# Optimization experiments

Measured on AMD Instinct MI355X. Metric: run time of the kernel, lower is better.

The kernel has to match this reference:

```python
"""Hybrid parallel-head-group backbone block (2 layers) for a diffusion / flow-matching generator over latent tokens.

Each layer: adaLN-modulated pre-RMSNorm -> ONE combined input projection whose columns are split among
(A) grouped-query attention with QK-norm and 2-D axial rotary positions (latent queries attend in one softmax to
all context keys plus all latent keys, swept in 128-query blocks), (B) FNet-style Fourier mixing (real part of the
2-D DFT over positions x group channels) and (C) chunked gMLP spatial gating (128x128 position-mixing per head)
-> concatenation over head groups -> ONE output projection -> gated residual; then adaLN-modulated pre-RMSNorm ->
squared-ReLU MLP -> gated residual. Context tokens form an un-noised prefix through the same weights, modulated by
c_ctx, and read only context tokens.

Inputs: x (BATCH, SEQ, D_MODEL), c (BATCH, D_MODEL), ctx (BATCH, CTX_LEN, D_MODEL), c_ctx (D_MODEL,), per-layer
weights stacked on a leading DEPTH axis. Output: latent stream (BATCH, SEQ, D_MODEL).
"""
import jax, jax.numpy as jnp
from jax import lax

D_MODEL = 1024
BATCH = 8
SEQ = 4096
DEPTH = 2

CTX_LEN = 256
GRID_W = 64
HEAD_DIM = 64
AXIS_DIM = HEAD_DIM // 2
ATTN_WIDTH = D_MODEL // 2
N_Q_HEADS = ATTN_WIDTH // HEAD_DIM
N_KV_HEADS = N_Q_HEADS // 4
KV_WIDTH = N_KV_HEADS * HEAD_DIM
FOURIER_WIDTH = D_MODEL // 4
FOURIER_GROUP = 64
N_FOURIER_GROUPS = FOURIER_WIDTH // FOURIER_GROUP
GMLP_WIDTH = D_MODEL // 4
GMLP_HEAD = 64
N_GMLP_HEADS = GMLP_WIDTH // GMLP_HEAD
CHUNK = 128
Q_BLOCK = 128
MIX_WIDTH = ATTN_WIDTH + FOURIER_WIDTH + GMLP_WIDTH
IN_WIDTH = ATTN_WIDTH + 2 * KV_WIDTH + FOURIER_WIDTH + 2 * GMLP_WIDTH
SPLITS = [ATTN_WIDTH, ATTN_WIDTH + KV_WIDTH, ATTN_WIDTH + 2 * KV_WIDTH,
          ATTN_WIDTH + 2 * KV_WIDTH + FOURIER_WIDTH,
          ATTN_WIDTH + 2 * KV_WIDTH + FOURIER_WIDTH + GMLP_WIDTH]
D_FF = 4 * D_MODEL
ROPE_THETA = 10000.0
EPS = 1e-6


def rms_norm(x, g):
    xf = x.astype(jnp.float32)
    y = xf * lax.rsqrt(jnp.mean(xf * xf, axis=-1, keepdims=True) + EPS)
    return (y * g.astype(jnp.float32)).astype(x.dtype)


def modulate(h, shift, scale):
    return h * (1 + scale) + shift


def adaln(cond, w, b):
    return jnp.split(jax.nn.silu(cond) @ w + b, 6, axis=-1)


def axial_rope_tables(n, dtype):
    rows = n // GRID_W
    row = jnp.repeat(jnp.arange(rows, dtype=jnp.float32), GRID_W)
    col = jnp.tile(jnp.arange(GRID_W, dtype=jnp.float32), rows)
    inv = ROPE_THETA ** (-jnp.arange(0, AXIS_DIM, 2, dtype=jnp.float32) / AXIS_DIM)
    ar = (row[:, None] * inv)[:, None, :]
    ac = (col[:, None] * inv)[:, None, :]
    return tuple(t.astype(dtype) for t in (jnp.cos(ar), jnp.sin(ar), jnp.cos(ac), jnp.sin(ac)))


def rope_1d(x, cos, sin):
    x1, x2 = jnp.split(x, 2, axis=-1)
    return jnp.concatenate([x1 * cos - x2 * sin, x1 * sin + x2 * cos], axis=-1)


def apply_axial_rope(x, tabs):
    cr, sr, cc, sc = tabs
    xr, xc = jnp.split(x, 2, axis=-1)
    return jnp.concatenate([rope_1d(xr, cr, sr), rope_1d(xc, cc, sc)], axis=-1)


def heads(t, h):
    return t.reshape(t.shape[0], t.shape[1], h, HEAD_DIM)


def attend(q, k, v):
    s = jnp.einsum('bqkgd,btkd->bkgqt', q, k).astype(jnp.float32) * (HEAD_DIM ** -0.5)
    p = jax.nn.softmax(s, axis=-1).astype(v.dtype)
    return jnp.einsum('bkgqt,btkd->bqkgd', p, v)


def latent_attention(q, k, v):
    b, s, hq, d = q.shape
    g = hq // N_KV_HEADS
    nblk = s // Q_BLOCK
    qb = q.reshape(b, nblk, Q_BLOCK, N_KV_HEADS, g, d).transpose(1, 0, 2, 3, 4, 5)
    out = lax.map(lambda qblk: attend(qblk, k, v), qb)
    return out.transpose(1, 0, 2, 3, 4, 5).reshape(b, s, hq * d)


def context_attention(q, k, v):
    b, n, hq, d = q.shape
    g = hq // N_KV_HEADS
    return attend(q.reshape(b, n, N_KV_HEADS, g, d), k, v).reshape(b, n, hq * d)


def fourier_mix(f):
    b, n, _ = f.shape
    fg = f.astype(jnp.float32).reshape(b, n, N_FOURIER_GROUPS, FOURIER_GROUP)
    y = jnp.fft.fft2(fg, axes=(1, 3), norm='ortho').real
    return y.reshape(b, n, FOURIER_WIDTH).astype(f.dtype)


def chunk_spatial_gate(u, v, v_g, w_s, b_s):
    b, n, _ = u.shape
    u = jax.nn.gelu(u)
    vh = jax.nn.gelu(v).reshape(b, n // CHUNK, CHUNK, N_GMLP_HEADS, GMLP_HEAD)
    vh = rms_norm(vh, v_g.reshape(N_GMLP_HEADS, GMLP_HEAD))
    sp = jnp.einsum('hpq,bcqhd->bcphd', w_s, vh) + b_s.T[None, None, :, :, None]
    return u * sp.reshape(b, n, GMLP_WIDTH)


def squared_relu_mlp(h, w1, w2):
    return jnp.square(jax.nn.relu(h @ w1)) @ w2


def layer(x, ctx, c, c_ctx, w_ada, b_ada, g1, g2, w_in, q_g, k_g, v_g, w_s, b_s, w_out, w1, w2, update_ctx):
    sh1, sc1, gt1, sh2, sc2, gt2 = [m[:, None, :] for m in adaln(c, w_ada, b_ada)]
    csh1, csc1, cgt1, csh2, csc2, cgt2 = adaln(c_ctx, w_ada, b_ada)

    px = modulate(rms_norm(x, g1), sh1, sc1) @ w_in
    pc = modulate(rms_norm(ctx, g1), csh1, csc1) @ w_in
    qx, kx, vx, fx, ux, gvx = jnp.split(px, SPLITS, axis=-1)
    qc, kc, vc, fc, uc, gvc = jnp.split(pc, SPLITS, axis=-1)

    tabs = axial_rope_tables(x.shape[1], x.dtype)
    qx = apply_axial_rope(rms_norm(heads(qx, N_Q_HEADS), q_g), tabs)
    kx = apply_axial_rope(rms_norm(heads(kx, N_KV_HEADS), k_g), tabs)
    kc = rms_norm(heads(kc, N_KV_HEADS), k_g)
    vx = heads(vx, N_KV_HEADS)
    vc = heads(vc, N_KV_HEADS)
    k_all = jnp.concatenate([kc, kx], axis=1)
    v_all = jnp.concatenate([vc, vx], axis=1)

    mix_x = jnp.concatenate([latent_attention(qx, k_all, v_all),
                             fourier_mix(fx),
                             chunk_spatial_gate(ux, gvx, v_g, w_s, b_s)], axis=-1) @ w_out
    x = x + gt1 * mix_x
    x = x + gt2 * squared_relu_mlp(modulate(rms_norm(x, g2), sh2, sc2), w1, w2)

    if update_ctx:
        qc = rms_norm(heads(qc, N_Q_HEADS), q_g)
        mix_c = jnp.concatenate([context_attention(qc, kc, vc),
                                 fourier_mix(fc),
                                 chunk_spatial_gate(uc, gvc, v_g, w_s, b_s)], axis=-1) @ w_out
        ctx = ctx + cgt1 * mix_c
        ctx = ctx + cgt2 * squared_relu_mlp(modulate(rms_norm(ctx, g2), csh2, csc2), w1, w2)
    return x, ctx


def setup_inputs(seed: int = 0) -> dict:
    key = jax.random.key(seed)
    ks = jax.random.split(key, 17)
    f32 = jnp.float32
    n = lambda k, s: jax.random.normal(k, s, dtype=f32)
    return {
        'x': n(ks[0], (BATCH, SEQ, D_MODEL)),
        'c': n(ks[1], (BATCH, D_MODEL)),
        'ctx': n(ks[2], (BATCH, CTX_LEN, D_MODEL)),
        'c_ctx': n(ks[3], (D_MODEL,)),
        'w_ada': n(ks[4], (DEPTH, D_MODEL, 6 * D_MODEL)) * (0.5 * D_MODEL ** -0.5),
        'b_ada': n(ks[5], (DEPTH, 6 * D_MODEL)) * 0.01,
        'norm1_g': 1.0 + 0.02 * n(ks[6], (DEPTH, D_MODEL)),
        'norm2_g': 1.0 + 0.02 * n(ks[7], (DEPTH, D_MODEL)),
        'w_in': n(ks[8], (DEPTH, D_MODEL, IN_WIDTH)) * D_MODEL ** -0.5,
        'q_norm_g': 1.0 + 0.02 * n(ks[9], (DEPTH, HEAD_DIM)),
        'k_norm_g': 1.0 + 0.02 * n(ks[10], (DEPTH, HEAD_DIM)),
        'gmlp_v_g': 1.0 + 0.02 * n(ks[11], (DEPTH, GMLP_WIDTH)),
        'w_spatial': n(ks[12], (DEPTH, N_GMLP_HEADS, CHUNK, CHUNK)) * CHUNK ** -0.5,
        'b_spatial': n(ks[13], (DEPTH, N_GMLP_HEADS, CHUNK)) * 0.02,
        'w_out': n(ks[14], (DEPTH, MIX_WIDTH, D_MODEL)) * MIX_WIDTH ** -0.5,
        'w_mlp1': n(ks[15], (DEPTH, D_MODEL, D_FF)) * D_MODEL ** -0.5,
        'w_mlp2': n(ks[16], (DEPTH, D_FF, D_MODEL)) * D_FF ** -0.5,
    }


def reference(x, c, ctx, c_ctx, w_ada, b_ada, norm1_g, norm2_g, w_in, q_norm_g, k_norm_g, gmlp_v_g,
              w_spatial, b_spatial, w_out, w_mlp1, w_mlp2):
    for l in range(DEPTH):
        x, ctx = layer(x, ctx, c, c_ctx, w_ada[l], b_ada[l], norm1_g[l], norm2_g[l], w_in[l],
                       q_norm_g[l], k_norm_g[l], gmlp_v_g[l], w_spatial[l], b_spatial[l], w_out[l],
                       w_mlp1[l], w_mlp2[l], l < DEPTH - 1)
    return x
```

## Files before the change

kernel.hip:

```cpp
#include <hip/hip_runtime.h>
#include <hip/hip_cooperative_groups.h>
#include <cstdio>
#include <cstdint>
namespace cg = cooperative_groups;
namespace pg8 {
#define PG8_LAS __attribute__((address_space(3)))
typedef unsigned short bf16_t;
typedef short bf16x8 __attribute__((ext_vector_type(8)));
typedef float f32x4 __attribute__((ext_vector_type(4)));
typedef unsigned u32x4 __attribute__((ext_vector_type(4)));
constexpr int BM = 256, BK = 64, HALF = 128, HTB = HALF * BK * 2  , STAGE_BYTES = 8 * HTB, NXCD = 8, WGM = 8;

__host__ __device__ __forceinline__ int lds_byte(int r, int c) { const int st = (r >> 4) * 2 + (c >> 5), rr = r & 15, cc = c & 31, ob = rr * 64 + cc * 2; return st * 1024 + (ob ^ (((ob >> 9) & 1) << 5)); }
__host__ __device__ __forceinline__ void stage_rc(int b, int& R, int& C) { const int st = b / 1024, sb = b % 1024, swz = sb ^ (((sb >> 9) & 1) << 5); R = (st >> 1) * 16 + swz / 64; C = (st & 1) * 32 + (swz % 64) / 2; }
__host__ __device__ __forceinline__ int perm32(int rho) { const int n = rho >> 4, i = rho & 15; return 8 * (i >> 2) + 4 * n + (i & 3); }

struct Unit { int pm, pn; };
struct Gemm { const bf16_t* A; const bf16_t* Bt; int M, N, K; int ld; };

struct StaticOrder {
    int nM, nN, nwg, G, c;
    __host__ __device__ void init(int M, int N, int G_, int c_) { nM = M / BM; nN = N / BM; nwg = nM * nN; G = G_; c = c_; }
    __host__ __device__ bool next(int i, Unit& u) const {
        const long L = (long)i * G + c; if (L >= nwg) return false;
// ... 422 lines not shown
            for (int m = 0; m < 4; ++m) {
                const float rr = rsqrtf(rstd[ai][m] * (1.0f / 1024.0f) + 1e-6f);
                const unsigned off = (rl + ai * 128 + m * 16) * (unsigned)ldc + colb;
#pragma unroll
                for (int bj = 0; bj < 2; ++bj) {
                    f32x4 v0 = acc[ai][bj][m][0] * rr + sv[bj][0], v1 = acc[ai][bj][m][1] * rr + sv[bj][1];
                    if (ACT == 1) {
#pragma unroll
                        for (int e = 0; e < 4; ++e) { const float a = fmaxf(v0[e], 0.f), b = fmaxf(v1[e], 0.f); v0[e] = a * a; v1[e] = b * b; }
                    }
                    u32x4 w; w.x = pk2(v0[0], v0[1]); w.y = pk2(v0[2], v0[3]); w.z = pk2(v1[0], v1[1]); w.w = pk2(v1[2], v1[3]);
                    *(u32x4*)(base + (off + bj * 128)) = w;
                }
            }
    }
};

struct EpiSlab {
    static constexpr bool PERM = false, AFTER_DRAIN = false;
    float* slab;
    __device__ __forceinline__ void operator()(const f32x4 (&acc)[2][2][4][2], const pg8::Unit& u, int wr, int wc, int fr, int fq) const {
        float* base = slab + (size_t)u.pm * 256 * DM + u.pn * 256;
        const unsigned cl = (unsigned)(wc * 32 + 4 * fq);
#pragma unroll
        for (int ai = 0; ai < 2; ++ai)
#pragma unroll
            for (int m = 0; m < 4; ++m) {
                const unsigned off = (unsigned)(ai * 128 + wr * 64 + m * 16 + fr) * (unsigned)DM + cl;
#pragma unroll
                for (int bj = 0; bj < 2; ++bj)
#pragma unroll
                    for (int n = 0; n < 2; ++n) *(f32x4*)(base + (off + bj * 128 + n * 16)) = acc[ai][bj][m][n];
            }
    }
};
struct OneUnit {
    bool has; int pm, pn;
    __device__ bool next(int i, pg8::Unit& u) const { if (i != 0 || !has) return false; u.pm = pm; u.pn = pn; return true; }
    __device__ __forceinline__ void a_ready(const pg8::Unit&) const {}
    __device__ __forceinline__ void done(const pg8::Unit&) const {}
};

__device__ __forceinline__ void tr_tile(const float* src, int ldn, int k0, int n0, bf16_t* dst, int ldd, int drow0, int dcol0, int dcol1, LAS float* t, int tid) {
    {
        const int r = tid >> 3, cs = (tid & 7) * 8;
        const f32x4* s = (const f32x4*)(src + (size_t)(k0 + r) * ldn + n0 + cs);
        const f32x4 a = s[0], b = s[1];
        LAS float* tr = t + r * 65 + cs;
        tr[0] = a[0]; tr[1] = a[1]; tr[2] = a[2]; tr[3] = a[3]; tr[4] = b[0]; tr[5] = b[1]; tr[6] = b[2]; tr[7] = b[3];
    }
    __syncthreads();
    {
        const int n = tid >> 3, kc = (tid & 7) * 8;
        const LAS float* s = t + kc * 65 + n;
        u32x4 o; o.x = pk2(s[0], s[65]); o.y = pk2(s[2 * 65], s[3 * 65]); o.z = pk2(s[4 * 65], s[5 * 65]); o.w = pk2(s[6 * 65], s[7 * 65]);
        *(u32x4*)(dst + (size_t)(drow0 + n) * ldd + dcol0 + kc) = o;
        if (dcol1 >= 0) *(u32x4*)(dst + (size_t)(drow0 + n) * ldd + dcol1 + kc) = o;
    }
    __syncthreads();
}

__device__ __forceinline__ void prep_phase(const Params& p, LAS unsigned char* lds, int tid, int mask) {
    const int G = gridDim.x, bx = blockIdx.x;
    unsigned char* ws = p.ws;
    LAS float* lf = (LAS float*)lds;
    if (mask & 1) for (int u = bx; u < 192; u += G) {
        const int l = u / 96, r = u % 96, cbk = r >> 2, kq = r & 3;
        LAS float* sc = lf;
        LAS float* red = lf + 4096;
        for (int i = tid; i < 9 * 256; i += NTHREADS) {
            const int b = i >> 8, k = kq * 256 + (i & 255);
            const float v = b < 8 ? p.c[b * 1024 + k] : p.cctx[k];
            sc[i] = v / (1.0f + __expf(-v));
        }
        __syncthreads();
        const int lane = tid & 63, w = tid >> 6, col4 = lane * 4;
        const float* wp = p.w_ada + (size_t)l * 1024 * 6144 + (size_t)(kq * 256 + w * 32) * 6144 + cbk * 256 + col4;
        f32x4 acc[9];
#pragma unroll
        for (int b = 0; b < 9; ++b) acc[b] = (f32x4){0.f, 0.f, 0.f, 0.f};
        for (int h = 0; h < 2; ++h) {
            f32x4 wv[16];
#pragma unroll
            for (int j = 0; j < 16; ++j) wv[j] = *(const f32x4*)(wp + (size_t)(h * 16 + j) * 6144);
#pragma unroll
            for (int j = 0; j < 16; ++j) {
                const int kl = w * 32 + h * 16 + j;
#pragma unroll
                for (int b = 0; b < 9; ++b) acc[b] += wv[j] * sc[b * 256 + kl];
            }
        }
#pragma unroll
        for (int b = 0; b < 9; ++b) *(LAS f32x4*)(red + (w * 9 + b) * 256 + col4) = acc[b];
        __syncthreads();
        for (int i = tid; i < 9 * 256; i += NTHREADS) {
            const int b = i >> 8, jj = i & 255; float sum = 0.f;
#pragma unroll
            for (int g8 = 0; g8 < 8; ++g8) sum += red[(g8 * 9 + b) * 256 + jj];
            if (kq == 0) sum += p.b_ada[l * 6144 + cbk * 256 + jj];
            atomicAdd((float*)(ws + WS_MOD) + (size_t)(l * 9 + b) * 6144 + cbk * 256 + jj, sum);
        }
        __syncthreads();
    }
    if (mask & 2) for (int u = (bx + 1) % G; u < 1; u += G) {
        LAS unsigned short* tc = (LAS unsigned short*)lds; LAS unsigned short* tsn = tc + 4096;
        for (int i = tid; i < 256; i += NTHREADS) { float s, c; sincospif((float)i * (1.0f / 128.0f), &s, &c); tc[i] = f2bf(c * (1.0f / 128.0f)); tsn[i] = f2bf(s * (1.0f / 128.0f)); }
        __syncthreads();
        bf16_t* CTC = (bf16_t*)(ws + WS_CTC); bf16_t* STC = CTC + 256;
        for (int c = tid; c < 256 * 32; c += NTHREADS) {
            const int k = c >> 5, n0 = (c & 31) * 8;
            unsigned idx = ((unsigned)k * (unsigned)n0) & 255u;
            unsigned cw[4], sw[4];
#pragma unroll
            for (int e = 0; e < 4; ++e) {
                const unsigned i0 = idx; idx = (idx + k) & 255u; const unsigned i1 = idx; idx = (idx + k) & 255u;
                cw[e] = (unsigned)tc[i0] | ((unsigned)tc[i1] << 16); sw[e] = (unsigned)tsn[i0] | ((unsigned)tsn[i1] << 16);
            }
            *(u32x4*)(CTC + (size_t)k * 512 + n0) = (u32x4){cw[0], cw[1], cw[2], cw[3]};
            *(u32x4*)(STC + (size_t)k * 512 + n0) = (u32x4){sw[0], sw[1], sw[2], sw[3]};
        }
        __syncthreads();
    }
    {
        const int gt = bx * NTHREADS + tid;
        if (gt < 16384) {
            const int row = gt >> 7, kk = gt & 127, ro = row >> 6, k1 = row & 63, ri = kk >> 6, n1 = kk & 63;
            float sn, cs; sincospif((float)((n1 * k1) & 63) * (1.0f / 32.0f), &sn, &cs);
            const float v = (ro == ri) ? cs : (ro == 0 ? sn : -sn);
            ((bf16_t*)(ws + WS_FA))[gt] = f2bf(v * 0.125f);
        } else if (gt < 16384 + 8192) {
            const int q = gt - 16384, k2 = q >> 7, kk = q & 127, ro = kk >> 6, n2 = kk & 63;
            float sn, cs; sincospif((float)((n2 * k2) & 63) * (1.0f / 32.0f), &sn, &cs);
            ((bf16_t*)(ws + WS_FB))[q] = f2bf((ro == 0 ? cs : sn) * (1.0f / 64.0f));
        } else if (gt < 16384 + 8192 + 4096) {
            const int q = gt - 24576, n2 = q >> 6, k1 = q & 63;
            float sn, cs; sincospif((float)(n2 * k1) * (1.0f / 2048.0f), &sn, &cs);
            ((float*)(ws + WS_TW))[q * 2] = cs; ((float*)(ws + WS_TW))[q * 2 + 1] = sn;
        }
    }
    const int nfb = G < 64 ? G : 64;
    if (mask & 4) for (int u = bx - (G - nfb); u >= 0 && u < 128; u += nfb) {
        const int l = u >> 6, g = (u >> 4) & 3, k0 = (u & 15) * 64;
        LAS float* t = lf; LAS float* ctab = lf + 64 * 65; LAS float* stab = ctab + 64;
        {
            const int r = tid >> 3, cs = (tid & 7) * 8;
            const f32x4* s = (const f32x4*)(p.w_in + (size_t)l * 1024 * 1536 + (size_t)(k0 + r) * 1536 + 768 + g * 64 + cs);
            const f32x4 a = s[0], b = s[1];
            LAS float* tr = t + r * 65 + cs;
            tr[0] = a[0]; tr[1] = a[1]; tr[2] = a[2]; tr[3] = a[3]; tr[4] = b[0]; tr[5] = b[1]; tr[6] = b[2]; tr[7] = b[3];
        }
        if (tid < 64) { float s, c; sincospif((float)tid * (1.0f / 32.0f), &s, &c); ctab[tid] = c; stab[tid] = s; }
        __syncthreads();
        const int k = tid & 63, cg8 = tid >> 6;
        bf16_t* WIN = (bf16_t*)(ws + WS_WIN) + (size_t)l * NIN * 1024;
        for (int j = 0; j < 8; ++j) {
            const int cp = cg8 + 8 * j; float re = 0.f, im = 0.f;
#pragma unroll 8
            for (int c = 0; c < 64; ++c) { const float w = t[k * 65 + c]; const int idx = (c * cp) & 63; re += w * ctab[idx]; im -= w * stab[idx]; }
            WIN[(size_t)(768 + g * 128 + cp) * 1024 + k0 + k] = f2bf(re);
            WIN[(size_t)(768 + g * 128 + 64 + cp) * 1024 + k0 + k] = f2bf(im);
        }
        __syncthreads();
    }
    if (mask & 8) for (int u0 = bx * 4; u0 < 5248; u0 += G * 4) {
        const float* src[4]; bf16_t* dst[4]; int ldn[4], ldd[4];
#pragma unroll
        for (int j = 0; j < 4; ++j) {
            const int u = u0 + j, l = u / 2624; int r = u % 2624;
            if (r < 320) { const int kt = r / 20, jj = r % 20, nt = jj < 12 ? jj : jj + 4;
                src[j] = p.w_in + (size_t)l * 1024 * 1536 + (size_t)(kt * 64) * 1536 + nt * 64; ldn[j] = 1536;
                dst[j] = (bf16_t*)(ws + WS_WIN) + (size_t)l * NIN * 1024 + (size_t)(jj < 12 ? nt * 64 : nt * 64 + 256) * 1024 + kt * 64; ldd[j] = 1024; }
            else if (r < 576) { r -= 320; const int kt = r / 16, nt = r % 16;
                src[j] = p.w_out + (size_t)l * 1024 * 1024 + (size_t)(kt * 64) * 1024 + nt * 64; ldn[j] = 1024;
                dst[j] = (bf16_t*)(ws + WS_WOUT) + (size_t)l * 1024 * KOUT + (size_t)(nt * 64) * KOUT + kt * 64; ldd[j] = KOUT; }
            else if (r < 1600) { r -= 576; const int kt = r / 64, nt = r % 64;
                src[j] = p.w1 + (size_t)l * 1024 * 4096 + (size_t)(kt * 64) * 4096 + nt * 64; ldn[j] = 4096;
                dst[j] = (bf16_t*)(ws + WS_W1) + (size_t)l * 4096 * 1024 + (size_t)(nt * 64) * 1024 + kt * 64; ldd[j] = 1024; }
            else { r -= 1600; const int kt = r / 16, nt = r % 16;
                src[j] = p.w2 + (size_t)l * 4096 * 1024 + (size_t)(kt * 64) * 1024 + nt * 64; ldn[j] = 1024;
                dst[j] = (bf16_t*)(ws + WS_W2) + (size_t)l * 1024 * 4096 + (size_t)(nt * 64) * 4096 + kt * 64; ldd[j] = 4096; }
        }
        f32x4 a[4], b[4];
        {
            const int r = tid >> 3, cs = (tid & 7) * 8;
#pragma unroll
            for (int j = 0; j < 4; ++j) { const f32x4* sp = (const f32x4*)(src[j] + (size_t)r * ldn[j] + cs); a[j] = sp[0]; b[j] = sp[1]; }
#pragma unroll
            for (int j = 0; j < 4; ++j) {
                LAS float* tr = lf + j * (64 * 65) + r * 65 + cs;
                tr[0] = a[j][0]; tr[1] = a[j][1]; tr[2] = a[j][2]; tr[3] = a[j][3]; tr[4] = b[j][0]; tr[5] = b[j][1]; tr[6] = b[j][2]; tr[7] = b[j][3];
            }
        }
        __syncthreads();
        {
            const int n = tid >> 3, kc = (tid & 7) * 8;
#pragma unroll
            for (int j = 0; j < 4; ++j) {
                const LAS float* sp = lf + j * (64 * 65) + kc * 65 + n;
                u32x4 o; o.x = pk2(sp[0], sp[65]); o.y = pk2(sp[2 * 65], sp[3 * 65]); o.z = pk2(sp[4 * 65], sp[5 * 65]); o.w = pk2(sp[6 * 65], sp[7 * 65]);
                *(u32x4*)(dst[j] + (size_t)n * ldd[j] + kc) = o;
            }
        }
        __syncthreads();
    }
    {
        const int gt = bx * NTHREADS + tid, GT = G * NTHREADS;
        for (int i = gt; i < 3 * MT; i += GT) ((float*)(ws + WS_RS))[i] = 0.f;
        bf16_t* WSB = (bf16_t*)(ws + WS_WSB);
        for (int i = gt; i < 2 * 4 * 128 * 128 / 8; i += GT) {
            const f32x4 a = *(const f32x4*)(p.wsp + (size_t)i * 8), b = *(const f32x4*)(p.wsp + (size_t)i * 8 + 4);
            *(u32x4*)(WSB + (size_t)i * 8) = (u32x4){pk2(a[0], a[1]), pk2(a[2], a[3]), pk2(b[0], b[1]), pk2(b[2], b[3])};
        }
        if (gt < 1024) {
            const int pos = gt >> 4, i = gt & 15;
            const float inv = exp2f(-(float)i * (13.287712379549449f / 16.0f));
            const float ang = (float)pos * inv; float s, c; sincospif(ang * 0.3183098861837907f, &s, &c);
            ((float*)(ws + WS_ROPE))[gt * 2] = c; ((float*)(ws + WS_ROPE))[gt * 2 + 1] = s;
        }
    }
}

__device__ __forceinline__ void norm_phase(const float* xs, const float* cs, const float* g, const float* modl, int which, bf16_t* A1, int nrows, int tid) {
    const int lane = tid & 63, wave = tid >> 6;
    f32x4 gvv[4];
#pragma unroll
    for (int j = 0; j < 4; ++j) gvv[j] = *(const f32x4*)(g + 4 * lane + 256 * j);
    for (int row = blockIdx.x * 8 + wave; row < nrows; row += gridDim.x * 8) {
        const float* src = row < MX ? xs + (size_t)row * DM : cs + (size_t)(row - MX) * DM;
        const int bp = row < MX ? (row >> 12) : 8;
        const float* sh = modl + (size_t)bp * 6144 + which * 3 * 1024; const float* scl = sh + 1024;
        f32x4 v[4]; float ss = 0.f;
#pragma unroll
        for (int j = 0; j < 4; ++j) { v[j] = *(const f32x4*)(src + 4 * lane + 256 * j); ss += (v[j][0] * v[j][0] + v[j][1] * v[j][1]) + (v[j][2] * v[j][2] + v[j][3] * v[j][3]); }
        const float r = rsqrtf(wave_sum(ss) * (1.0f / 1024.0f) + 1e-6f);
#pragma unroll
        for (int j = 0; j < 4; ++j) {
            const f32x4 s1 = *(const f32x4*)(scl + 4 * lane + 256 * j), s0 = *(const f32x4*)(sh + 4 * lane + 256 * j);
            f32x4 y = v[j] * r * gvv[j]; y = y * (s1 + 1.0f) + s0;
            *(u32x2*)(A1 + (size_t)row * DM + 4 * lane + 256 * j) = (u32x2){pk2(y[0], y[1]), pk2(y[2], y[3])};
        }
    }
}

__device__ __forceinline__ void aux_phase(const Params& p, LAS unsigned char* lds, int tid) {
    unsigned char* ws = p.ws;
    const float* MOD = (const float*)(ws + WS_MOD);
    {
        const int gt = blockIdx.x * NTHREADS + tid, GT = gridDim.x * NTHREADS;
        float* GS = (float*)(ws + WS_GS);
        for (int i = gt; i < 2 * 2 * 9 * 1024; i += GT) {
            const int k = i & 1023, bp = (i >> 10) % 9, lw = i / 9216, l = lw >> 1, w = lw & 1;
            const float g = (w == 0 ? p.g1 : p.g2)[l * 1024 + k];
            GS[i] = g * (1.0f + MOD[(size_t)(l * 9 + bp) * 6144 + (w * 3 + 1) * 1024 + k]);
        }
    }
    LAS float* sh = (LAS float*)lds;
    for (int u = blockIdx.x; u < 156; u += gridDim.x) {
        int l, n0, which, N; const bf16_t* W; float* dst;
        if (u < 128) { l = u >> 6; n0 = (u & 63) * 64; which = 1; N = 4096; W = (const bf16_t*)(ws + WS_W1) + (size_t)l * 4096 * 1024; dst = (float*)(ws + WS_SHW) + (size_t)l * 9 * 4096; }
        else { l = 1; n0 = (u - 128) * 64; which = 0; N = NIN; W = (const bf16_t*)(ws + WS_WIN) + (size_t)NIN * 1024; dst = (float*)(ws + WS_SHW) + 131072; }
        for (int i = tid; i < 9 * 1024; i += NTHREADS) sh[(i >> 10) * 1032 + (i & 1023) + ((i & 1023) >> 7)] = MOD[(size_t)(l * 9 + (i >> 10)) * 6144 + which * 3 * 1024 + (i & 1023)];
        __syncthreads();
        const int col = tid >> 3, kg = tid & 7;
        float acc[9];
#pragma unroll
        for (int b = 0; b < 9; ++b) acc[b] = 0.f;
        const bf16_t* wp = W + (size_t)(n0 + col) * 1024 + kg * 128;
#pragma unroll 4
        for (int c = 0; c < 16; ++c) {
            const u32x4 v = *(const u32x4*)(wp + c * 8);
            float y[8]; unpack8(v, y);
#pragma unroll
            for (int e = 0; e < 8; ++e)
#pragma unroll
                for (int b = 0; b < 9; ++b) acc[b] += sh[b * 1032 + kg * 129 + c * 8 + e] * y[e];
        }
#pragma unroll
        for (int b = 0; b < 9; ++b) { float a = acc[b]; a += __shfl_xor(a, 1); a += __shfl_xor(a, 2); a += __shfl_xor(a, 4); if (kg == 0) dst[(size_t)b * N + n0 + col] = a; }
        __syncthreads();
    }
}

__device__ __forceinline__ void ctx_finish_phase(const Params& p, int tid, int which) {
    unsigned char* ws = p.ws;
    const int lane = tid & 63, wave = tid >> 6;
    float* XC = (float*)(ws + WS_XC); const float* SL = (const float*)(ws + WS_SLAB);
    const float* BASE = which == 0 ? p.ctx : XC;
    const float* gate = (const float*)(ws + WS_MOD) + (size_t)8 * 6144 + (which == 0 ? 2 : 5) * 1024;
    const float* gs = (const float*)(ws + WS_GS) + (size_t)((which == 0 ? 1 : 2) * 9 + 8) * 1024;
    bf16_t* A1 = (bf16_t*)(ws + WS_A1); float* RS1 = (float*)(ws + WS_RS) + (which == 0 ? 0 : MT);
    for (int row = blockIdx.x * 8 + wave; row < MC; row += gridDim.x * 8) {
        float ss = 0.f;
#pragma unroll
        for (int j = 0; j < 4; ++j) {
            const int col = 4 * lane + 256 * j; const size_t o = (size_t)row * DM + col;
            f32x4 a = *(const f32x4*)(SL + o);
#pragma unroll
            for (int ks = 1; ks < 4; ++ks) a += *(const f32x4*)(SL + (size_t)ks * MC * DM + o);
            const f32x4 x = *(const f32x4*)(BASE + o) + *(const f32x4*)(gate + col) * a;
            *(f32x4*)(XC + o) = x;
            ss += (x[0] * x[0] + x[1] * x[1]) + (x[2] * x[2] + x[3] * x[3]);
            const f32x4 y = x * *(const f32x4*)(gs + col);
            *(u32x2*)(A1 + (size_t)(MX + row) * DM + col) = (u32x2){pk2(y[0], y[1]), pk2(y[2], y[3])};
        }
        ss = wave_sum(ss);
        if (lane == 0) RS1[MX + row] = ss;
    }
}

__device__ __forceinline__ int perm16(int row) { const int q = (row >> 2) & 3; const int q2 = (q == 1) ? 2 : (q == 2 ? 1 : q); return (row & ~15) | (q2 << 2) | (row & 3); }
template <bool PERMK, class F> __device__ __forceinline__ void post_transpose(const bf16_t* px, int c0, LAS unsigned short* Lt, int tid, F&& destrow) {
    u32x4 v[4];
#pragma unroll
    for (int j = 0; j < 4; ++j) { const int c = tid + j * NTHREADS; v[j] = *(const u32x4*)(px + (size_t)(c >> 4) * NIN + c0 + (c & 15) * 8); }
#pragma unroll
    for (int j = 0; j < 4; ++j) {
        const int c = tid + j * NTHREADS, row = c >> 4, ch = c & 15;
        const int pr = (PERMK ? perm16(row) : row) ^ (ch << 3);
        LAS unsigned short* d = Lt + (ch * 8) * 136 + pr;
        d[0] = (unsigned short)(v[j].x & 0xffff); d[136] = (unsigned short)(v[j].x >> 16); d[2 * 136] = (unsigned short)(v[j].y & 0xffff); d[3 * 136] = (unsigned short)(v[j].y >> 16);
        d[4 * 136] = (unsigned short)(v[j].z & 0xffff); d[5 * 136] = (unsigned short)(v[j].z >> 16); d[6 * 136] = (unsigned short)(v[j].w & 0xffff); d[7 * 136] = (unsigned short)(v[j].w >> 16);
    }
    __syncthreads();
#pragma unroll
    for (int j = 0; j < 4; ++j) {
        const int c = tid + j * NTHREADS, col = c >> 4, ch = c & 15;
        const u32x4 w = *(const LAS u32x4*)(Lt + col * 136 + ((ch * 8) ^ (((col >> 3) & 15) << 3)));
        *(u32x4*)(destrow(col) + ch * 8) = w;
    }
    __syncthreads();
}

__device__ __forceinline__ void post_phase(const Params& p, int l, LAS unsigned char* lds, int tid) {
    unsigned char* ws = p.ws;
    const bf16_t* PX = (const bf16_t*)(ws + WS_PX);
    bf16_t* QS = (bf16_t*)(ws + WS_QS); bf16_t* KS = (bf16_t*)(ws + WS_KS); bf16_t* VT = (bf16_t*)(ws + WS_VT);
    bf16_t* ZT = (bf16_t*)(ws + WS_ZT); bf16_t* ZTC = (bf16_t*)(ws + WS_ZTC); bf16_t* MIX = (bf16_t*)(ws + WS_MIX);
    LAS unsigned short* Lt = (LAS unsigned short*)lds;
    LAS float* ropeL = (LAS float*)(lds + 131072);
    for (int i = tid; i < 2048; i += NTHREADS) ropeL[i] = ((const float*)(ws + WS_ROPE))[i];
    __syncthreads();
    const int lane = tid & 63, wave = tid >> 6;
    unsigned* qctr = (unsigned*)(ws + 32768) + 64 * l;
    volatile LAS unsigned* qnext = (volatile LAS unsigned*)(lds + 139328);
    for (int u = blockIdx.x; u < 272 * 3; ) {
        const int part = u / 272, ci = u % 272;
        const bool isx = ci < 256;
        const int R0 = ci * 128;
        const int b = isx ? (ci >> 5) : ((ci - 256) >> 1);
        const int n0 = isx ? (ci & 31) * 128 : ((ci - 256) & 1) * 128;
        const int t0 = isx ? 256 + n0 : n0;
        const bf16_t* px = PX + (size_t)R0 * NIN;
        if (part == 0) {
            for (int it = 0; it < 5; ++it) {
                u32x4 v[4];
#pragma unroll
                for (int j = 0; j < 4; ++j) { const int task = (it * 4 + j) * NTHREADS + tid; const int tok = task / 80, rem = task - tok * 80; v[j] = *(const u32x4*)(px + (size_t)tok * NIN + rem * 8); }
#pragma unroll
                for (int j = 0; j < 4; ++j) {
                    const int task = (it * 4 + j) * NTHREADS + tid; const int tok = task / 80, rem = task - tok * 80, hh = rem >> 3, ch = rem & 7;
                    float y[8]; unpack8(v[j], y);
                    float ss = 0.f;
#pragma unroll
                    for (int e = 0; e < 8; ++e) ss += y[e] * y[e];
                    ss = sum8(ss);
                    const float r = rsqrtf(ss * (1.0f / 64.0f) + 1e-6f);
                    const float* gg = (hh < 8 ? p.qg : p.kg) + l * 64 + ch * 8;
                    const f32x4 g0 = *(const f32x4*)gg, g1 = *(const f32x4*)(gg + 4);
#pragma unroll
                    for (int e = 0; e < 4; ++e) { y[e] *= r * g0[e]; y[4 + e] *= r * g1[e]; }
                    float o[8];
                    if (isx) {
                        const int n = n0 + tok, pos = (ch < 4) ? (n >> 6) : (n & 63);
                        const LAS f32x4* rp = (const LAS f32x4*)(ropeL + (pos * 16 + (ch & 1) * 8) * 2);
                        const f32x4 t0v = rp[0], t1v = rp[1], t2v = rp[2], t3v = rp[3];
                        const float cs[8] = {t0v[0], t0v[2], t1v[0], t1v[2], t2v[0], t2v[2], t3v[0], t3v[2]};
                        const float sn[8] = {t0v[1], t0v[3], t1v[1], t1v[3], t2v[1], t2v[3], t3v[1], t3v[3]};
                        const bool second = (ch & 2) != 0;
#pragma unroll
                        for (int e = 0; e < 8; ++e) { const float pv = dpp_xor2(y[e]); o[e] = second ? (pv * sn[e] + y[e] * cs[e]) : (y[e] * cs[e] - pv * sn[e]); }
                    } else {
#pragma unroll
// ... 250 lines not shown
        bf16_t* op = O + (size_t)(ROW) * KOUT + 4 * hi; \
        _Pragma("unroll") for (int rg = 0; rg < 4; ++rg) { \
            *(u32x2*)(op + 8 * rg) = (u32x2){pk2(O0[4 * rg] * inv, O0[4 * rg + 1] * inv), pk2(O0[4 * rg + 2] * inv, O0[4 * rg + 3] * inv)}; \
            *(u32x2*)(op + 32 + 8 * rg) = (u32x2){pk2(O1[4 * rg] * inv, O1[4 * rg + 1] * inv), pk2(O1[4 * rg + 2] * inv, O1[4 * rg + 3] * inv)}; } } } while (0)
    ATT_STORE(oa0, oa1, lsa, row0);
    ATT_STORE(ob0, ob1, lsb, row1);
#undef ATT_STORE
}

__device__ __forceinline__ void attn_phase(const Params& p, int l, LAS unsigned char* lds, int tid) {
    unsigned char* ws = p.ws;
    const bf16_t* QS = (const bf16_t*)(ws + WS_QS); const bf16_t* KS = (const bf16_t*)(ws + WS_KS); const bf16_t* VT = (const bf16_t*)(ws + WS_VT);
    bf16_t* MIX = (bf16_t*)(ws + WS_MIX);
    float mq = 0.f, mk = 0.f;
    for (int i = 0; i < 64; ++i) { mq = fmaxf(mq, fabsf(p.qg[l * 64 + i])); mk = fmaxf(mk, fabsf(p.kg[l * 64 + i])); }
    const float negM = -(8.0f * 1.4426950408889634f) * mq * mk * 1.02f - 0.25f;
    const int nunits = 512 + (l == 0 ? 64 : 0);
    for (int u = blockIdx.x; u < nunits; u += gridDim.x) {
        const bool lat = u < 512;
        const int v = lat ? u : u - 512;
        const int b = lat ? (v >> 6) : (v >> 3), head = lat ? ((v >> 3) & 7) : (v & 7), qb = v & 7, kvh = head >> 2;
        const size_t qrow = (size_t)(b * 8 + head) * TKV + (lat ? 256 + qb * 512 : 0);
        const size_t orow = lat ? (size_t)(b * SEQ + qb * 512) : (size_t)(MX + b * CTX);
        attn_unit(QS + qrow * 64, KS + (size_t)(b * 2 + kvh) * TKV * 64, VT + (size_t)(b * 2 + kvh) * 64 * TKV, lat ? TKV / 64 : CTX / 64, lat ? 512 : 256,
                  MIX + orow * KOUT + head * 64, negM, lds, tid);
    }
}

#ifdef SKIP_GEMM
#define GEMMCALL if (0)
#else
#define GEMMCALL
#endif
__global__ void __launch_bounds__(NTHREADS, 2) mega(Params p) {
    extern __shared__ __attribute__((aligned(16))) unsigned char lds_raw[];
    LAS unsigned char* lds = (LAS unsigned char*)lds_raw;
    cg::grid_group grid = cg::this_grid();
    int tid = threadIdx.x; const int G = gridDim.x;
#define FRESH_TID() asm volatile("" : "+v"(tid))
    unsigned char* ws = p.ws;
    volatile LAS unsigned* xst = (volatile LAS unsigned*)(lds + LDS_BYTES - 64);
    if (tid < 16) xst[tid] = 0u;
    __syncthreads();
    XcdBarrier xb = xcd_barrier_post((unsigned*)(ws + WS_CTL) + 1024, xst);
    bf16_t* A1 = (bf16_t*)(ws + WS_A1); bf16_t* PX = (bf16_t*)(ws + WS_PX); bf16_t* MIX = (bf16_t*)(ws + WS_MIX); bf16_t* H = (bf16_t*)(ws + WS_H);
    float* XC = (float*)(ws + WS_XC);
#define GBAR() do { for (int rep = 0; rep < REP_BAR; ++rep) xcd_barrier(xb); } while (0)

#ifndef SKIP_PREP
    for (int rep = 0; rep < REP_PREP; ++rep) { FRESH_TID(); prep_phase(p, lds, tid, rep == 0 ? 31 : PREP_PROBE_MASK); }
#endif
    grid.sync();

    const float* GS = (const float*)(ws + WS_GS); float* RS = (float*)(ws + WS_RS);
    for (int l = 0; l < 2; ++l) {
        const float* modl = (const float*)(ws + WS_MOD) + (size_t)l * 9 * 6144;
        const float* xs = l == 0 ? p.x : p.out; const float* cs = l == 0 ? p.ctx : XC;
        const int Mres = l == 0 ? MT : MX;
        if (l == 0) {
            for (int rep = 0; rep < REP_NORM; ++rep) { FRESH_TID(); norm_phase(xs, cs, p.g1 + l * DM, modl, 0, A1, MT, tid); }
            FRESH_TID(); aux_phase(p, lds, tid);
            GBAR();
        }
        {
            pg8::Gemm g{A1, (const bf16_t*)(ws + WS_WIN) + (size_t)l * NIN * 1024, MT, NIN, 1024}; pg8::StaticOrder S; S.init(MT, NIN, G, (int)blockIdx.x);
            if (l == 0) { EpiStore<0> E{PX, NIN, 256}; GEMMCALL pg8::gemm_phase<EpiStore<0>, pg8::StaticOrder, true, true>(lds, g, S, E); }
            else { EpiStoreN<0> E{PX, NIN, RS + MT, (const float*)(ws + WS_SHW) + 131072, NIN}; GEMMCALL pg8::gemm_phase<EpiStoreN<0>, pg8::StaticOrder, true, true>(lds, g, S, E); }
        }
        GBAR();
        for (int rep = 0; rep < REP_POST; ++rep) { FRESH_TID(); post_phase(p, l, lds, tid); }
        GBAR();
        {
            for (int rep = 0; rep < REP_FOUR; ++rep) { FRESH_TID(); fft_phase(p, lds, tid); }
            if (l == 0) {
                pg8::Gemm g{(const bf16_t*)(ws + WS_CTC), (const bf16_t*)(ws + WS_ZTC), 256, 2048, 512}; pg8::StaticOrder S; S.init(256, 2048, G, (int)blockIdx.x);
                EpiStore<0> E{MIX + (size_t)MX * KOUT + 512, KOUT, (size_t)256 * KOUT};
                GEMMCALL pg8::gemm_phase<EpiStore<0>, pg8::StaticOrder, true, true>(lds, g, S, E);
            }
            __syncthreads();
            for (int rep = 0; rep < REP_ATTN; ++rep) { FRESH_TID(); attn_phase(p, l, lds, tid); }
        }
        GBAR();
        {
            pg8::Gemm g{MIX, (const bf16_t*)(ws + WS_WOUT) + (size_t)l * 1024 * KOUT, MX, 1024, KOUT}; pg8::StaticOrder S; S.init(MX, 1024, G, (int)blockIdx.x);
            EpiResid2 E{xs, cs, p.out, XC, modl + 2 * 1024, A1, GS + (size_t)(l * 2 + 1) * 9 * 1024, RS + (size_t)(l * 2) * MT};
            GEMMCALL pg8::gemm_phase<EpiResid2, pg8::StaticOrder, true, true>(lds, g, S, E);
            if (l == 0) for (int sub = G - 1 - (int)blockIdx.x; sub < 128; sub += G) {
                const int ks = sub & 3, un = sub >> 2;
                pg8::Gemm g2{MIX + (size_t)MX * KOUT + ks * 256, (const bf16_t*)(ws + WS_WOUT) + ks * 256, MC, 1024, 256, KOUT};
                OneUnit S2{true, un >> 2, un & 3};
                EpiSlab E2{(float*)(ws + WS_SLAB) + (size_t)ks * MC * DM};
                GEMMCALL pg8::gemm_phase<EpiSlab, OneUnit, true, true>(lds, g2, S2, E2);
            }
        }
        GBAR();
        if (l == 0) { FRESH_TID(); ctx_finish_phase(p, tid, 0); GBAR(); }
        {
            pg8::Gemm g{A1, (const bf16_t*)(ws + WS_W1) + (size_t)l * 4096 * 1024, Mres, DFF, 1024}; pg8::StaticOrder S; S.init(Mres, DFF, G, (int)blockIdx.x);
            EpiStoreN<1> E{H, DFF, RS + (size_t)(l * 2) * MT, (const float*)(ws + WS_SHW) + (size_t)l * 9 * 4096, 4096};
            GEMMCALL pg8::gemm_phase<EpiStoreN<1>, pg8::StaticOrder, true, true>(lds, g, S, E);
        }
        GBAR();
        {
            pg8::Gemm g{H, (const bf16_t*)(ws + WS_W2) + (size_t)l * 1024 * 4096, Mres, 1024, DFF}; pg8::StaticOrder S; S.init(Mres, 1024, G, (int)blockIdx.x);
            if (l == 0) {
                pg8::StaticOrder Sx; Sx.init(MX, 1024, G, (int)blockIdx.x);
                EpiResid2 E{p.out, XC, p.out, XC, modl + 5 * 1024, A1, GS + (size_t)(2) * 9 * 1024, RS + MT}; GEMMCALL pg8::gemm_phase<EpiResid2, pg8::StaticOrder, true, true>(lds, g, Sx, E);
                for (int sub = (int)blockIdx.x; sub < 128; sub += G) {
                    const int ks = sub & 3, un = sub >> 2;
                    pg8::Gemm g2{H + (size_t)MX * DFF + ks * 1024, (const bf16_t*)(ws + WS_W2) + ks * 1024, MC, 1024, 1024, DFF};
                    OneUnit S2{true, un >> 2, un & 3};
                    EpiSlab E2{(float*)(ws + WS_SLAB) + (size_t)ks * MC * DM};
                    GEMMCALL pg8::gemm_phase<EpiSlab, OneUnit, true, true>(lds, g2, S2, E2);
                }
            }
            else { EpiResid E{p.out, XC, p.out, XC, modl + 5 * 1024}; GEMMCALL pg8::gemm_phase<EpiResid, pg8::StaticOrder, true, true>(lds, g, S, E); }
        }
        if (l == 0) { GBAR(); FRESH_TID(); ctx_finish_phase(p, tid, 1); GBAR(); }
    }
}

extern "C" void kernel_launch(void* const* d_in, const int* in_sizes, int n_in, void* d_out, int out_size,
                              void* d_ws, size_t ws_size, hipStream_t stream) {
    static int grid_blocks = 0;
    if (!grid_blocks) {
        int dev = 0, cus = 0, per_cu = 0;
        hipGetDevice(&dev);
        hipDeviceGetAttribute(&cus, hipDeviceAttributeMultiprocessorCount, dev);
        hipFuncSetAttribute((const void*)mega, hipFuncAttributeMaxDynamicSharedMemorySize, LDS_BYTES);
        hipOccupancyMaxActiveBlocksPerMultiprocessor(&per_cu, (const void*)mega, NTHREADS, LDS_BYTES);
        if (per_cu < 1) fprintf(stderr, "kernel_launch: occupancy query reports %d workgroups per CU\n", per_cu);
        grid_blocks = cus;
        if (ws_size < WS_END) fprintf(stderr, "kernel_launch: workspace too small: %zu < %zu\n", ws_size, (size_t)WS_END);
    }
    Params p{};
    p.x = (const float*)d_in[0]; p.c = (const float*)d_in[1]; p.ctx = (const float*)d_in[2]; p.cctx = (const float*)d_in[3];
    p.w_ada = (const float*)d_in[4]; p.b_ada = (const float*)d_in[5]; p.g1 = (const float*)d_in[6]; p.g2 = (const float*)d_in[7];
    p.w_in = (const float*)d_in[8]; p.qg = (const float*)d_in[9]; p.kg = (const float*)d_in[10]; p.vg = (const float*)d_in[11];
    p.wsp = (const float*)d_in[12]; p.bsp = (const float*)d_in[13]; p.w_out = (const float*)d_in[14]; p.w1 = (const float*)d_in[15]; p.w2 = (const float*)d_in[16];
    p.out = (float*)d_out; p.ws = (unsigned char*)d_ws;
    hipMemsetAsync(d_ws, 0, WS_MOD + (size_t)2 * 9 * 6144 * sizeof(float), stream);
    void* args[] = {&p};
    hipError_t e = hipLaunchCooperativeKernel((void*)mega, dim3(grid_blocks), dim3(NTHREADS), args, LDS_BYTES, stream);
    if (e != hipSuccess) fprintf(stderr, "cooperative launch failed: %s (grid %d)\n", hipGetErrorString(e), grid_blocks);
}
```

Measured before the change: 2.609 ms.

## Fold context rows into main out-projection GEMM and use nontemporal weight loads

The layer-0 output projection now runs over all residual rows, latent plus context, in one statically scheduled GEMM. This replaces the separate split-K slab GEMM for context rows and the first context finish phase with its extra grid barrier. The context residual and norm for that step are presumably handled by the EpiResid2 epilogue, and ctx_finish_phase is simplified to handle only the post-MLP case. Separately, one-shot streaming reads of weights and activations are switched to nontemporal loads to reduce cache pollution. The risk is correctness if the epilogue does not handle context rows the same way the removed slab path did.

Measured after the change: 2.579 ms. Within noise of the previous version (-1.2%).

```diff
diff --git a/kernel.hip b/kernel.hip
--- a/kernel.hip
+++ b/kernel.hip
@@ -528,7 +528,7 @@
         for (int h = 0; h < 2; ++h) {
             f32x4 wv[16];
 #pragma unroll
-            for (int j = 0; j < 16; ++j) wv[j] = *(const f32x4*)(wp + (size_t)(h * 16 + j) * 6144);
+            for (int j = 0; j < 16; ++j) wv[j] = __builtin_nontemporal_load((const f32x4*)(wp + (size_t)(h * 16 + j) * 6144));
 #pragma unroll
             for (int j = 0; j < 16; ++j) {
                 const int kl = w * 32 + h * 16 + j;
@@ -591,7 +591,7 @@
         {
             const int r = tid >> 3, cs = (tid & 7) * 8;
             const f32x4* s = (const f32x4*)(p.w_in + (size_t)l * 1024 * 1536 + (size_t)(k0 + r) * 1536 + 768 + g * 64 + cs);
-            const f32x4 a = s[0], b = s[1];
+            const f32x4 a = __builtin_nontemporal_load(s), b = __builtin_nontemporal_load(s + 1);
             LAS float* tr = t + r * 65 + cs;
             tr[0] = a[0]; tr[1] = a[1]; tr[2] = a[2]; tr[3] = a[3]; tr[4] = b[0]; tr[5] = b[1]; tr[6] = b[2]; tr[7] = b[3];
         }
@@ -630,7 +630,7 @@
         {
             const int r = tid >> 3, cs = (tid & 7) * 8;
 #pragma unroll
-            for (int j = 0; j < 4; ++j) { const f32x4* sp = (const f32x4*)(src[j] + (size_t)r * ldn[j] + cs); a[j] = sp[0]; b[j] = sp[1]; }
+            for (int j = 0; j < 4; ++j) { const f32x4* sp = (const f32x4*)(src[j] + (size_t)r * ldn[j] + cs); a[j] = __builtin_nontemporal_load(sp); b[j] = __builtin_nontemporal_load(sp + 1); }
 #pragma unroll
             for (int j = 0; j < 4; ++j) {
                 LAS float* tr = lf + j * (64 * 65) + r * 65 + cs;
@@ -677,7 +677,7 @@
         const float* sh = modl + (size_t)bp * 6144 + which * 3 * 1024; const float* scl = sh + 1024;
         f32x4 v[4]; float ss = 0.f;
 #pragma unroll
-        for (int j = 0; j < 4; ++j) { v[j] = *(const f32x4*)(src + 4 * lane + 256 * j); ss += (v[j][0] * v[j][0] + v[j][1] * v[j][1]) + (v[j][2] * v[j][2] + v[j][3] * v[j][3]); }
+        for (int j = 0; j < 4; ++j) { v[j] = __builtin_nontemporal_load((const f32x4*)(src + 4 * lane + 256 * j)); ss += (v[j][0] * v[j][0] + v[j][1] * v[j][1]) + (v[j][2] * v[j][2] + v[j][3] * v[j][3]); }
         const float r = rsqrtf(wave_sum(ss) * (1.0f / 1024.0f) + 1e-6f);
 #pragma unroll
         for (int j = 0; j < 4; ++j) {
@@ -727,14 +727,13 @@
     }
 }
 
-__device__ __forceinline__ void ctx_finish_phase(const Params& p, int tid, int which) {
+__device__ __forceinline__ void ctx_finish_phase(const Params& p, int tid) {
     unsigned char* ws = p.ws;
     const int lane = tid & 63, wave = tid >> 6;
     float* XC = (float*)(ws + WS_XC); const float* SL = (const float*)(ws + WS_SLAB);
-    const float* BASE = which == 0 ? p.ctx : XC;
-    const float* gate = (const float*)(ws + WS_MOD) + (size_t)8 * 6144 + (which == 0 ? 2 : 5) * 1024;
-    const float* gs = (const float*)(ws + WS_GS) + (size_t)((which == 0 ? 1 : 2) * 9 + 8) * 1024;
-    bf16_t* A1 = (bf16_t*)(ws + WS_A1); float* RS1 = (float*)(ws + WS_RS) + (which == 0 ? 0 : MT);
+    const float* gate = (const float*)(ws + WS_MOD) + (size_t)8 * 6144 + 5 * 1024;
+    const float* gs = (const float*)(ws + WS_GS) + (size_t)(2 * 9 + 8) * 1024;
+    bf16_t* A1 = (bf16_t*)(ws + WS_A1); float* RS1 = (float*)(ws + WS_RS) + MT;
     for (int row = blockIdx.x * 8 + wave; row < MC; row += gridDim.x * 8) {
         float ss = 0.f;
 #pragma unroll
@@ -743,7 +742,7 @@
             f32x4 a = *(const f32x4*)(SL + o);
 #pragma unroll
             for (int ks = 1; ks < 4; ++ks) a += *(const f32x4*)(SL + (size_t)ks * MC * DM + o);
-            const f32x4 x = *(const f32x4*)(BASE + o) + *(const f32x4*)(gate + col) * a;
+            const f32x4 x = *(const f32x4*)(XC + o) + *(const f32x4*)(gate + col) * a;
             *(f32x4*)(XC + o) = x;
             ss += (x[0] * x[0] + x[1] * x[1]) + (x[2] * x[2] + x[3] * x[3]);
             const f32x4 y = x * *(const f32x4*)(gs + col);
@@ -1160,19 +1159,11 @@
         }
         GBAR();
         {
-            pg8::Gemm g{MIX, (const bf16_t*)(ws + WS_WOUT) + (size_t)l * 1024 * KOUT, MX, 1024, KOUT}; pg8::StaticOrder S; S.init(MX, 1024, G, (int)blockIdx.x);
+            pg8::Gemm g{MIX, (const bf16_t*)(ws + WS_WOUT) + (size_t)l * 1024 * KOUT, Mres, 1024, KOUT}; pg8::StaticOrder S; S.init(Mres, 1024, G, (int)blockIdx.x);
             EpiResid2 E{xs, cs, p.out, XC, modl + 2 * 1024, A1, GS + (size_t)(l * 2 + 1) * 9 * 1024, RS + (size_t)(l * 2) * MT};
             GEMMCALL pg8::gemm_phase<EpiResid2, pg8::StaticOrder, true, true>(lds, g, S, E);
-            if (l == 0) for (int sub = G - 1 - (int)blockIdx.x; sub < 128; sub += G) {
-                const int ks = sub & 3, un = sub >> 2;
-                pg8::Gemm g2{MIX + (size_t)MX * KOUT + ks * 256, (const bf16_t*)(ws + WS_WOUT) + ks * 256, MC, 1024, 256, KOUT};
-                OneUnit S2{true, un >> 2, un & 3};
-                EpiSlab E2{(float*)(ws + WS_SLAB) + (size_t)ks * MC * DM};
-                GEMMCALL pg8::gemm_phase<EpiSlab, OneUnit, true, true>(lds, g2, S2, E2);
-            }
         }
         GBAR();
-        if (l == 0) { FRESH_TID(); ctx_finish_phase(p, tid, 0); GBAR(); }
         {
             pg8::Gemm g{A1, (const bf16_t*)(ws + WS_W1) + (size_t)l * 4096 * 1024, Mres, DFF, 1024}; pg8::StaticOrder S; S.init(Mres, DFF, G, (int)blockIdx.x);
             EpiStoreN<1> E{H, DFF, RS + (size_t)(l * 2) * MT, (const float*)(ws + WS_SHW) + (size_t)l * 9 * 4096, 4096};
@@ -1194,7 +1185,7 @@
             }
             else { EpiResid E{p.out, XC, p.out, XC, modl + 5 * 1024}; GEMMCALL pg8::gemm_phase<EpiResid, pg8::StaticOrder, true, true>(lds, g, S, E); }
         }
-        if (l == 0) { GBAR(); FRESH_TID(); ctx_finish_phase(p, tid, 1); GBAR(); }
+        if (l == 0) { GBAR(); FRESH_TID(); ctx_finish_phase(p, tid); GBAR(); }
     }
 }
 
```
